# Kernel tuning notes

Hardware: AMD Instinct MI355X
Metric: run time of the kernel (lower is better)

Reference implementation:

```python
import jax
import jax.numpy as jnp
from jax import lax

D_MODEL = 2048
BATCH = 4
SEQ = 2048
DEPTH = 4
DEC_BATCH = 128
DEC_SEQ = 8
PAST_LEN = 16384

W_GLA = 3 * D_MODEL // 8
W_LRU = 3 * D_MODEL // 8
W_RET = D_MODEL - W_GLA - W_LRU
H_GLA = 4
DV_GLA = W_GLA // H_GLA
DK_GLA = DV_GLA // 2
GLA_RANK = 16
GLA_TAU = 16.0
H_LRU = 8
BLK_LRU = W_LRU // H_LRU
LRU_CONV = 4
LRU_C = 8.0
H_RET = 4
DK_RET = W_RET // H_RET
DV_RET = W_RET // H_RET
ROPE_BASE = 10000.0
D_FF = 5632
FFN_CONV = 3
CHUNK = 64
EPS = 1e-6
IN_SIZES = (H_GLA * DK_GLA, H_GLA * DK_GLA, W_GLA, GLA_RANK, W_GLA, W_LRU, W_LRU, W_RET, W_RET, W_RET, W_RET)
N_IN = sum(IN_SIZES)


def _rmsnorm(x, g):
    xf = x.astype(jnp.float32)
    y = xf * lax.rsqrt(jnp.mean(xf * xf, axis=-1, keepdims=True) + EPS)
    return y.astype(x.dtype) * g


def _head_rmsnorm(o, g):
    y = o * lax.rsqrt(jnp.mean(o * o, axis=-1, keepdims=True) + EPS)
    B, T, H, Dv = o.shape
    return y.reshape(B, T, H * Dv) * g.astype(jnp.float32)


def _split_cols(z, sizes):
    outs = []
    off = 0
    for s in sizes:
        outs.append(z[..., off:off + s])
        off += s
    return outs


def _causal_dwconv(x, buf, w, b):
    K = w.shape[0]
    T = x.shape[1]
    xe = jnp.concatenate([buf.astype(x.dtype), x], axis=1)
    y = xe[:, 0:T] * w[0] + b
    for k in range(1, K):
        y = y + xe[:, k:k + T] * w[k]
    return y, xe[:, T:]


def _chunk_len(T):
    return CHUNK if T % CHUNK == 0 else T


def _to_chunks(a, C):
    B, T, H, X = a.shape
    return a.reshape(B, T // C, C, H, X).transpose(1, 0, 3, 2, 4)


def _from_chunks(a):
    N, B, H, C, X = a.shape
    return a.transpose(1, 0, 3, 2, 4).reshape(B, N * C, H, X)


def _rope(x, pos):
    half = x.shape[-1] // 2
    freqs = ROPE_BASE ** (-jnp.arange(half, dtype=jnp.float32) / half)
    ang = pos.astype(jnp.float32)[:, None] * freqs[None, :]
    cos = jnp.cos(ang)[None, :, None, :]
    sin = jnp.sin(ang)[None, :, None, :]
    x1 = x[..., :half].astype(jnp.float32)
    x2 = x[..., half:].astype(jnp.float32)
    return jnp.concatenate([x1 * cos - x2 * sin, x1 * sin + x2 * cos], axis=-1).astype(x.dtype)


def _gla(q, k, v, log_a, S0):
    T = q.shape[1]
    C = _chunk_len(T)
    f32 = jnp.float32
    causal = jnp.tril(jnp.ones((C, C), dtype=bool))[:, :, None]

    def step(S, inp):
        qc, kc, vc, ac = inp
        b = jnp.cumsum(ac, axis=2)
        diff = b[:, :, :, None, :] - b[:, :, None, :, :]
        decay = jnp.exp(jnp.where(causal, diff, -jnp.inf))
        att = jnp.einsum('bhtd,bhsd,bhtsd->bhts', qc, kc, decay)
        o = jnp.einsum('bhts,bhsv->bhtv', att, vc) + jnp.einsum('bhtd,bhdv->bhtv', qc * jnp.exp(b), S)
        b_last = b[:, :, -1:, :]
        S = jnp.exp(b_last[:, :, 0, :])[..., None] * S + jnp.einsum('bhsd,bhsv->bhdv', kc * jnp.exp(b_last - b), vc)
        return S, o

    xs = (_to_chunks(q.astype(f32), C), _to_chunks(k.astype(f32), C), _to_chunks(v.astype(f32), C), _to_chunks(log_a.astype(f32), C))
    S, o = lax.scan(step, S0.astype(f32), xs)
    return _from_chunks(o), S.astype(S0.dtype)


def _retention(q, k, v, S0):
    T = q.shape[1]
    H = q.shape[2]
    C = _chunk_len(T)
    f32 = jnp.float32
    log_g = jnp.log1p(-jnp.exp2(-5.0 - jnp.arange(H, dtype=f32)))
    idx = jnp.arange(C, dtype=f32)
    rel = idx[:, None] - idx[None, :]
    decay_in = jnp.where(rel[None] >= 0, jnp.exp(jnp.maximum(rel, 0.0)[None] * log_g[:, None, None]), 0.0)
    q_dec = jnp.exp((idx + 1.0)[None, :] * log_g[:, None])[None, :, :, None]
    k_dec = jnp.exp((C - 1.0 - idx)[None, :] * log_g[:, None])[None, :, :, None]
    c_dec = jnp.exp(C * log_g)[None, :, None, None]

    def step(S, inp):
        qc, kc, vc = inp
        att = jnp.einsum('bhtd,bhsd->bhts', qc, kc) * decay_in[None]
        o = jnp.einsum('bhts,bhsv->bhtv', att, vc) + jnp.einsum('bhtd,bhdv->bhtv', qc, S) * q_dec
        S = c_dec * S + jnp.einsum('bhsd,bhsv->bhdv', kc * k_dec, vc)
        return S, o

    xs = (_to_chunks(q.astype(f32), C), _to_chunks(k.astype(f32), C), _to_chunks(v.astype(f32), C))
    S, o = lax.scan(step, S0.astype(f32), xs)
    return _from_chunks(o), S.astype(S0.dtype)


def _lin_combine(left, right):
    a1, b1 = left
    a2, b2 = right
    return a1 * a2, a2 * b1 + b2


def _rglru(xc, h0, w_a, b_a, w_x, b_x, lam):
    B, T, W = xc.shape
    f32 = jnp.float32
    xf = xc.astype(f32)
    xb = xf.reshape(B, T, H_LRU, W // H_LRU)
    r = jax.nn.sigmoid(jnp.einsum('bthi,hij->bthj', xb, w_a.astype(f32)).reshape(B, T, W) + b_a.astype(f32))
    i = jax.nn.sigmoid(jnp.einsum('bthi,hij->bthj', xb, w_x.astype(f32)).reshape(B, T, W) + b_x.astype(f32))
    log_a = -LRU_C * r * jax.nn.softplus(-lam.astype(f32))
    a = jnp.exp(log_a)
    u = jnp.sqrt(-jnp.expm1(2.0 * log_a)) * (i * xf)
    u = u.at[:, 0].add(a[:, 0] * h0.astype(f32))
    _, h = lax.associative_scan(_lin_combine, (a, u), axis=1)
    return h, h[:, -1].astype(h0.dtype)


def _token_mixers(hn, pos, S_gla, S_ret, h_lru, buf_lru, w_in, gla_w_alpha, gla_b_alpha, gla_norm_g,
                  lru_conv_w, lru_conv_b, lru_w_a, lru_b_a, lru_w_x, lru_b_x, lru_lambda, ret_norm_g, w_out):
    B, T, _ = hn.shape
    f32 = jnp.float32
    z = hn @ w_in
    gq, gk, gv, g_lr, g_gate, l_x, l_gate, rq, rk, rv, r_gate = _split_cols(z, IN_SIZES)
    q = gq.reshape(B, T, H_GLA, DK_GLA) * (DK_GLA ** -0.5)
    k = gk.reshape(B, T, H_GLA, DK_GLA)
    v = gv.reshape(B, T, H_GLA, DV_GLA)
    log_a = jax.nn.log_sigmoid((g_lr @ gla_w_alpha + gla_b_alpha).astype(f32)) / GLA_TAU
    o, S_gla = _gla(q, k, v, log_a.reshape(B, T, H_GLA, DK_GLA), S_gla)
    o_gla = _head_rmsnorm(o, gla_norm_g) * jax.nn.silu(g_gate.astype(f32))
    xc, buf_lru = _causal_dwconv(l_x, buf_lru, lru_conv_w, lru_conv_b)
    h, h_lru = _rglru(xc, h_lru, lru_w_a, lru_b_a, lru_w_x, lru_b_x, lru_lambda)
    o_lru = h * jax.nn.gelu(l_gate.astype(f32))
    q = _rope(rq.reshape(B, T, H_RET, DK_RET), pos) * (DK_RET ** -0.5)
    k = _rope(rk.reshape(B, T, H_RET, DK_RET), pos)
    v = rv.reshape(B, T, H_RET, DV_RET)
    o, S_ret = _retention(q, k, v, S_ret)
    o_ret = _head_rmsnorm(o, ret_norm_g) * jax.nn.silu(r_gate.astype(f32))
    mixed = jnp.concatenate([o_gla, o_lru, o_ret], axis=-1).astype(hn.dtype)
    return mixed @ w_out, S_gla, S_ret, h_lru, buf_lru


def _conv_ffn(hn, buf, w_up, conv_w, conv_b, w_down):
    up = hn @ w_up
    u, buf = _causal_dwconv(up, buf, conv_w, conv_b)
    gate = u[..., :D_FF]
    val = u[..., D_FF:]
    return (jax.nn.silu(gate) * val) @ w_down, buf


def _run_group(x, c, start, st_gla, st_ret, st_lru, st_lru_conv, st_ffn_conv,
               norm1_g, norm2_g, final_g, w_ada, b_ada, w_in, gla_w_alpha, gla_b_alpha, gla_norm_g,
               lru_conv_w, lru_conv_b, lru_w_a, lru_b_a, lru_w_x, lru_b_x, lru_lambda, ret_norm_g, w_out,
               ffn_w_up, ffn_conv_w, ffn_conv_b, ffn_w_down):
    T = x.shape[1]
    pos = start + jnp.arange(T, dtype=jnp.int32)
    n_gla, n_ret, n_lru, n_lconv, n_fconv = [], [], [], [], []
    c_act = jax.nn.silu(c)
    for l in range(DEPTH):
        mod = c_act @ w_ada[l] + b_ada[l]
        sh1, sc1, g1, sh2, sc2, g2 = jnp.split(mod, 6, axis=-1)
        hn = _rmsnorm(x, norm1_g[l]) * (1 + sc1[:, None]) + sh1[:, None]
        m, S_gla, S_ret, h_lru, b_lru = _token_mixers(
            hn, pos, st_gla[l], st_ret[l], st_lru[l], st_lru_conv[l], w_in[l], gla_w_alpha[l], gla_b_alpha[l],
            gla_norm_g[l], lru_conv_w[l], lru_conv_b[l], lru_w_a[l], lru_b_a[l], lru_w_x[l], lru_b_x[l],
            lru_lambda[l], ret_norm_g[l], w_out[l])
        x = x + g1[:, None] * m
        hn = _rmsnorm(x, norm2_g[l]) * (1 + sc2[:, None]) + sh2[:, None]
        f, b_ffn = _conv_ffn(hn, st_ffn_conv[l], ffn_w_up[l], ffn_conv_w[l], ffn_conv_b[l], ffn_w_down[l])
        x = x + g2[:, None] * f
        n_gla.append(S_gla)
        n_ret.append(S_ret)
        n_lru.append(h_lru)
        n_lconv.append(b_lru)
        n_fconv.append(b_ffn)
    y = _rmsnorm(x, final_g)
    return y, jnp.stack(n_gla), jnp.stack(n_ret), jnp.stack(n_lru), jnp.stack(n_lconv), jnp.stack(n_fconv)


def setup_inputs(seed: int = 0) -> dict:
    key = jax.random.key(seed)
    ks = jax.random.split(key, 32)
    f32 = jnp.float32
    D = D_MODEL

    def nrm(k, shape, scale):
        return jax.random.normal(k, shape, f32) * scale

    a_c = jax.random.uniform(ks[24], (DEPTH, W_LRU), f32, 0.9, 0.999)
    a0 = a_c ** (1.0 / LRU_C)
    return {
        'x_prompt': nrm(ks[0], (BATCH, SEQ, D), 1.0),
        'x_sample': nrm(ks[1], (DEC_BATCH, DEC_SEQ, D), 1.0),
        'state_gla': nrm(ks[2], (DEPTH, DEC_BATCH, H_GLA, DK_GLA, DV_GLA), 1.0),
        'state_ret': nrm(ks[3], (DEPTH, DEC_BATCH, H_RET, DK_RET, DV_RET), 1.0),
        'state_lru': nrm(ks[4], (DEPTH, DEC_BATCH, W_LRU), 0.5),
        'state_lru_conv': nrm(ks[5], (DEPTH, DEC_BATCH, LRU_CONV - 1, W_LRU), 1.0),
        'state_ffn_conv': nrm(ks[6], (DEPTH, DEC_BATCH, FFN_CONV - 1, 2 * D_FF), 1.0),
        'c_prompt': nrm(ks[7], (BATCH, D), 1.0),
        'c_sample': nrm(ks[8], (DEC_BATCH, D), 1.0),
        'norm1_g': 1.0 + nrm(ks[9], (DEPTH, D), 0.02),
        'norm2_g': 1.0 + nrm(ks[10], (DEPTH, D), 0.02),
        'final_g': 1.0 + nrm(ks[11], (D,), 0.02),
        'w_ada': nrm(ks[12], (DEPTH, D, 6 * D), 0.5 * D ** -0.5),
        'b_ada': nrm(ks[13], (DEPTH, 6 * D), 0.02),
        'w_in': nrm(ks[14], (DEPTH, D, N_IN), D ** -0.5),
# ... rest of the reference not shown
```

## Files before the change

### kernel.hip

```cpp
#include <hip/hip_runtime.h>
#include <cstdio>
#include <cstdint>
#include <cmath>
namespace cfg {
constexpr int D = 2048, BATCH = 4, SEQ = 2048, DEPTH = 4, DEC_BATCH = 128, DEC_SEQ = 8, PAST = 16384;
constexpr int W_GLA = 768, W_LRU = 768, W_RET = 512;
constexpr int H_GLA = 4, DV_GLA = 192, DK_GLA = 96, GLA_RANK = 16;
constexpr int H_LRU = 8, BLK_LRU = 96;
constexpr float LRU_C = 8.0f;
constexpr int H_RET = 4, DK_RET = 128, DV_RET = 128;
constexpr int D_FF = 5632;
constexpr int N_IN = 5904;
constexpr int MP = BATCH * SEQ, MS = DEC_BATCH * DEC_SEQ, M = MP + MS, NSEQ = BATCH + DEC_BATCH;
constexpr int Z_GQ = 0, Z_GK = 384, Z_GV = 768, Z_GLR = 1536, Z_GG = 1552, Z_LX = 2320, Z_LG = 3088, Z_RQ = 3856, Z_RK = 4368, Z_RV = 4880, Z_RG = 5392;
enum { I_XP = 0, I_XS, I_SGLA, I_SRET, I_SLRU, I_SLCONV, I_SFCONV, I_CP, I_CS, I_N1G, I_N2G, I_FG, I_WADA, I_BADA, I_WIN, I_GWA, I_GBA, I_GNG, I_LCW, I_LCB, I_LWA, I_LBA, I_LWX, I_LBX, I_LLAM, I_RNG, I_WOUT, I_WUP, I_FCW, I_FCB, I_WDOWN, N_INPUTS };
constexpr size_t O_YP = 0;
constexpr size_t O_YS = O_YP + (size_t)MP * D;
constexpr size_t O_GLA_P = O_YS + (size_t)MS * D;
constexpr size_t O_RET_P = O_GLA_P + (size_t)DEPTH * BATCH * H_GLA * DK_GLA * DV_GLA;
constexpr size_t O_LRU_P = O_RET_P + (size_t)DEPTH * BATCH * H_RET * DK_RET * DV_RET;
constexpr size_t O_LCONV_P = O_LRU_P + (size_t)DEPTH * BATCH * W_LRU;
constexpr size_t O_FCONV_P = O_LCONV_P + (size_t)DEPTH * BATCH * 3 * W_LRU;
constexpr size_t O_GLA_S = O_FCONV_P + (size_t)DEPTH * BATCH * 2 * 2 * D_FF;
constexpr size_t O_RET_S = O_GLA_S + (size_t)DEPTH * DEC_BATCH * H_GLA * DK_GLA * DV_GLA;
// ... 952 lines not shown
                bf16_t gv[32];
#pragma unroll
                for (int tt = 0; tt < 32; ++tt) gv[tt] = zg[(size_t)(32 * qh + tt) * ZLD];
#pragma unroll
                for (int tt = 0; tt < 32; ++tt) { const int t = 32 * qh + tt; hc = LA[t * 96 + ch] * hc + U[t * 96 + ch]; mo[(size_t)t * D] = f2bf(hc * gelu_t(bf2f(gv[tt]))); }
                if (pc == NCH - 1 && qh == 1) F.out[O_LRU_P + ((size_t)l * BATCH + pb) * W_LRU + g * 96 + ch] = hc; }
        }
    } else if (MODE == 1) {
        if (act) {
            bf16_t gv[32]; float h0v[4];
#pragma unroll
            for (int tt = 0; tt < 32; ++tt) gv[tt] = zg[(size_t)(32 * qh + tt) * ZLD];
#pragma unroll
            for (int sg = 0; sg < 4; ++sg) h0v[sg] = P.slru[(size_t)((rc - MP / 64) * 8 + 4 * qh + sg) * W_LRU + g * 96 + ch];
#pragma unroll
            for (int sg = 0; sg < 4; ++sg) { const int seg = 4 * qh + sg; const int bs = (rc - MP / 64) * 8 + seg; const size_t si = (size_t)bs * W_LRU + g * 96 + ch;
                float hc = h0v[sg];
#pragma unroll
                for (int tt = 0; tt < 8; ++tt) { const int t = 8 * seg + tt; hc = LA[t * 96 + ch] * hc + U[t * 96 + ch]; mo[(size_t)t * D] = f2bf(hc * gelu_t(bf2f(gv[8 * sg + tt]))); }
                F.out[O_LRU_S + (size_t)l * DEC_BATCH * W_LRU + si] = hc; } }
    }
    hbar(H, lane);
}

__device__ __forceinline__ void lru_out_unit(Frame& F, Half& H, const LP& P, int l, int rc, int g) {
    const int lane = fresh_lane(), wid = fresh_s(F.wave) & 3, tid = wid * 64 + lane;
    LAS float* PH = (LAS float*)H.lds;
    const int ch = tid % 96, qh = tid / 96; const bool act = tid < 192; const int pb = rc / NCH, pc = rc % NCH; const size_t row0 = (size_t)rc * 64;
    unsigned wv[32]; bf16_t gv[32]; float hs = 0.f;
    if (act) { const unsigned* ag = ((const unsigned*)(F.ws + fwo((unsigned)(WS_LAG >> 8)))) + (row0 + 32 * qh) * W_LRU + g * 96 + ch;
        const bf16_t* zg = ((bf16_t*)(F.ws + fwo((unsigned)(WS_Z >> 8)))) + (row0 + 32 * qh) * ZLD + F_LG + g * 96 + ch;
#pragma unroll
        for (int tt = 0; tt < 32; ++tt) { wv[tt] = ag[(size_t)tt * W_LRU]; gv[tt] = zg[(size_t)tt * ZLD]; }
        hs = ((float*)(F.ws + fwo((unsigned)(WS_LHS >> 8))))[((size_t)(pb * NCH + pc)) * W_LRU + g * 96 + ch];
        if (qh == 0) { float Pp = 1.f, Hh = 0.f;
#pragma unroll
            for (int tt = 0; tt < 32; ++tt) { const float a = __builtin_amdgcn_exp2f(__builtin_bit_cast(float, wv[tt] << 16)); Hh = a * Hh + __builtin_bit_cast(float, wv[tt] & 0xffff0000u); Pp *= a; }
            PH[ch * 2] = Pp; PH[ch * 2 + 1] = Hh; } }
    hbar(H, lane);
    if (act) { float hc = hs; if (qh == 1) hc = PH[ch * 2] * hc + PH[ch * 2 + 1];
        bf16_t* mo = ((bf16_t*)(F.ws + fwo((unsigned)(WS_MIX >> 8)))) + (row0 + 32 * qh) * D + W_GLA + g * 96 + ch;
#pragma unroll
        for (int tt = 0; tt < 32; ++tt) { hc = __builtin_amdgcn_exp2f(__builtin_bit_cast(float, wv[tt] << 16)) * hc + __builtin_bit_cast(float, wv[tt] & 0xffff0000u); mo[(size_t)tt * D] = f2bf(hc * gelu_t(bf2f(gv[tt]))); }
        if (pc == NCH - 1 && qh == 1) F.out[O_LRU_P + ((size_t)l * BATCH + pb) * W_LRU + g * 96 + ch] = hc; }
    hbar(H, lane);
}

constexpr int U_PG = BATCH * NCH * 4;
constexpr int U_PL = BATCH * NCH * 8;
constexpr int U_SG = DEC_BATCH * 4;
constexpr int U_SL = (MS / 64) * 8;
__device__ __forceinline__ LP make_lp(Frame& F, int l) {
    LP P; P.gwa = INP(I_GWA) + (size_t)l * GLA_RANK * 384; P.gba = INP(I_GBA) + (size_t)l * 384; P.gng = INP(I_GNG) + (size_t)l * W_GLA; P.rng = INP(I_RNG) + (size_t)l * W_RET;
    P.lcw = INP(I_LCW) + (size_t)l * 4 * W_LRU; P.lcb = INP(I_LCB) + (size_t)l * W_LRU; P.lba = INP(I_LBA) + (size_t)l * W_LRU; P.lbx = INP(I_LBX) + (size_t)l * W_LRU;
    P.spl = ((float*)(F.ws + fwo((unsigned)(WS_SPL >> 8)))) + (size_t)l * W_LRU;
    P.sgla = INP(I_SGLA); P.sret = INP(I_SRET); P.slru = INP(I_SLRU) + (size_t)l * DEC_BATCH * W_LRU; P.slconv = INP(I_SLCONV) + (size_t)l * DEC_BATCH * 3 * W_LRU;
    return P;
}
#ifndef UMASK
#define UMASK 0xFF
#endif
#define UM(k) ((F.umask >> (k)) & 1)
#define HUNIT_LOOP(NU_, OFF_, BODY_) do { for (int r = (int)(((unsigned)wk + (unsigned)NW - (unsigned)((OFF_) % NW)) % (unsigned)NW); r < (NU_); r += NW) { BODY_; } } while (0)
__device__ __forceinline__ void phase_ma(Frame& F, Half& H, int l) {
    const LP P = make_lp(F, l); const int NW = 2 * F.G, wk = 2 * (int)blockIdx.x + H.hid;
    if (UM(5)) HUNIT_LOOP(U_PL, 0, (lru_unit<0, false>(F, H, P, l, r >> 3, r & 7)));
    if (UM(0)) HUNIT_LOOP(U_SG, U_PL, mix_sample_unit<0>(F, H, P, l, r >> 2, r & 3));
    if (UM(1)) HUNIT_LOOP(U_SG, U_PL + U_SG, mix_sample_unit<1>(F, H, P, l, r >> 2, r & 3));
    if (UM(3)) HUNIT_LOOP(U_PG, U_PL + 2 * U_SG, (mix_prompt_unit<0, 0>(F, H, P, l, r / (NCH * 4), (r >> 2) % NCH, r & 3)));
    if (UM(4)) HUNIT_LOOP(U_PG, U_PL + 2 * U_SG + U_PG, (mix_prompt_unit<1, 0>(F, H, P, l, r / (NCH * 4), (r >> 2) % NCH, r & 3)));
    if (UM(2)) HUNIT_LOOP(U_SL, U_PL + 2 * U_SG + 2 * U_PG, (lru_unit<1, true>(F, H, P, l, MP / 64 + (r >> 3), r & 7)));
}
__device__ __forceinline__ void phase_mc(Frame& F, Half& H, int l) {
    const LP P = make_lp(F, l); const int NW = 2 * F.G, wk = 2 * (int)blockIdx.x + H.hid;
    if (UM(6)) HUNIT_LOOP(U_PG, 0, (mix_prompt_unit<0, 1>(F, H, P, l, r / (NCH * 4), (r >> 2) % NCH, r & 3)));
    if (UM(7)) HUNIT_LOOP(U_PG, U_PG, (mix_prompt_unit<1, 1>(F, H, P, l, r / (NCH * 4), (r >> 2) % NCH, r & 3)));
    if (UM(2)) HUNIT_LOOP(U_PL, 2 * U_PG, lru_out_unit(F, H, P, l, r >> 3, r & 7));
}
template <int KIND> __device__ __forceinline__ void mb_item(Frame& F, int l, int it) {
    typedef MK<KIND> K; constexpr int DK = K::DK, DV = K::DV, NQ = KIND ? 2 : 1, QPR = DK / (4 * NQ);
    const int dq = it % QPR, j = (it / QPR) % DV, h = (it / (QPR * DV)) % 4, b = it / (QPR * DV * 4); const int d0 = 4 * NQ * dq;
    const bf16_t* DS = KIND ? ((bf16_t*)(F.ws + fwo((unsigned)(WS_DSR >> 8)))) : ((bf16_t*)(F.ws + fwo((unsigned)(WS_DSG >> 8)))); bf16_t* SS = KIND ? ((bf16_t*)(F.ws + fwo((unsigned)(WS_SSR >> 8)))) : ((bf16_t*)(F.ws + fwo((unsigned)(WS_SSG >> 8))));
    f32x4 S[NQ]; f32x4 cdec = {0.f, 0.f, 0.f, 0.f}; if (KIND) { const float e = fexp(64.f * ret_logg(h)); cdec = (f32x4){e, e, e, e}; }
#pragma unroll
    for (int q = 0; q < NQ; ++q) S[q] = (f32x4){0.f, 0.f, 0.f, 0.f};
    const float* DECp = ((float*)(F.ws + fwo((unsigned)(WS_DECG >> 8))));
#pragma unroll 1
    for (int c0 = 0; c0 < NCH; c0 += 16) { u32x2 ds[16][NQ]; f32x4 dc[16];
#pragma unroll
        for (int k = 0; k < 16; ++k) { const size_t ub = (size_t)(b * NCH + c0 + k) * 4 + h; dc[k] = KIND ? cdec : *(const f32x4*)(DECp + ub * DK + d0);
#pragma unroll
            for (int q = 0; q < NQ; ++q) ds[k][q] = __builtin_nontemporal_load((const u32x2*)(DS + ub * (size_t)(DV * DK) + (size_t)j * DK + d0 + 4 * q)); }
#pragma unroll
        for (int k = 0; k < 16; ++k) { const size_t ub = (size_t)(b * NCH + c0 + k) * 4 + h; const size_t e = ub * (size_t)(DV * DK) + (size_t)j * DK + d0;
#pragma unroll
            for (int q = 0; q < NQ; ++q) { *(u32x2*)(SS + e + 4 * q) = (u32x2){cvt_pk(S[q][0], S[q][1]), cvt_pk(S[q][2], S[q][3])};
                const f32x4 dv = {__builtin_bit_cast(float, ds[k][q].x << 16), __builtin_bit_cast(float, ds[k][q].x & 0xffff0000u), __builtin_bit_cast(float, ds[k][q].y << 16), __builtin_bit_cast(float, ds[k][q].y & 0xffff0000u)};
                S[q] = dc[k] * S[q] + dv; } } }
    float* o = F.out + (KIND ? O_RET_P : O_GLA_P) + (((size_t)l * BATCH + b) * 4 + h) * (size_t)(DK * DV) + j;
#pragma unroll
    for (int q = 0; q < NQ; ++q)
#pragma unroll
        for (int i = 0; i < 4; ++i) o[(size_t)(d0 + 4 * q + i) * DV] = S[q][i];
}
__device__ __forceinline__ void phase_mb(Frame& F, int l) {
    constexpr int NG_ = BATCH * 4 * DV_GLA * (DK_GLA / 4), NR_ = BATCH * 4 * DV_RET * (DK_RET / 8), NL_ = BATCH * W_LRU;
    const int gt = (int)blockIdx.x * NTHR + fresh_s(F.wave) * 64 + fresh_lane(), NGT = F.G * NTHR;
    for (int it = gt; it < NG_ + NR_ + NL_; it += NGT) {
        if (it < NG_) mb_item<0>(F, l, it);
        else if (it < NG_ + NR_) mb_item<1>(F, l, it - NG_);
        else { const int r = it - NG_ - NR_, b = r / W_LRU, ch = r % W_LRU; float hc = 0.f;
            const float* lab = ((float*)(F.ws + fwo((unsigned)(WS_LAB >> 8)))); float* lhs = ((float*)(F.ws + fwo((unsigned)(WS_LHS >> 8)))); f32x2 ab[NCH];
#pragma unroll
            for (int c = 0; c < NCH; ++c) ab[c] = *(const f32x2*)(lab + ((size_t)(b * NCH + c) * W_LRU + ch) * 2);
#pragma unroll
            for (int c = 0; c < NCH; ++c) { lhs[(size_t)(b * NCH + c) * W_LRU + ch] = hc; hc = ab[c].x * hc + ab[c].y; } }
    }
}
__device__ __forceinline__ void phase_fx(Frame& F, int l) {
    const int gt = (int)blockIdx.x * NTHR + fresh_s(F.wave) * 64 + fresh_lane(), NGT = F.G * NTHR;
    const float* cw = INP(I_FCW) + (size_t)l * 3 * 2 * D_FF; const float* cb = INP(I_FCB) + (size_t)l * 2 * D_FF;
    for (int it = gt; it < (MP / 256) * (D_FF / 4); it += NGT) { const int pm = it / (D_FF / 4), f = 4 * (it % (D_FF / 4)), pn = f >> 7, cc = f & 127;
        const float* R1 = ((float*)(F.ws + fwo((unsigned)(WS_RAW >> 8)))) + (size_t)pm * 4 * (2 * D_FF) + pn * 256 + cc;
        if ((pm & 7) != 0) { const float* R0 = R1 - 4 * (2 * D_FF);
            f32x4 ug[2], uv[2];
#pragma unroll
            for (int p = 0; p < 2; ++p) { const int col = p * D_FF + f;
                const f32x4 xm2 = *(const f32x4*)(R0 + 2 * (2 * D_FF) + p * 128), xm1 = *(const f32x4*)(R0 + 3 * (2 * D_FF) + p * 128), x0 = *(const f32x4*)(R1 + p * 128), x1 = *(const f32x4*)(R1 + (2 * D_FF) + p * 128);
                const f32x4 w0 = *(const f32x4*)(cw + col), w1 = *(const f32x4*)(cw + 2 * D_FF + col), w2 = *(const f32x4*)(cw + 4 * D_FF + col), bb = *(const f32x4*)(cb + col);
                const f32x4 u0 = w0 * xm2 + w1 * xm1 + w2 * x0 + bb, u1 = w0 * xm1 + w1 * x0 + w2 * x1 + bb;
                if (p == 0) { ug[0] = u0; ug[1] = u1; } else { uv[0] = u0; uv[1] = u1; } }
            bf16_t* hp = ((bf16_t*)(F.ws + fwo((unsigned)(WS_H >> 8)))) + ((size_t)pm * 256) * D_FF + f;
#pragma unroll
            for (int r = 0; r < 2; ++r) *(u32x2*)(hp + (size_t)r * D_FF) = (u32x2){cvt_pk(siluf(ug[r][0]) * uv[r][0], siluf(ug[r][1]) * uv[r][1]), cvt_pk(siluf(ug[r][2]) * uv[r][2], siluf(ug[r][3]) * uv[r][3])}; }
        if ((pm & 7) == 7) { const int b = pm >> 3;
#pragma unroll
            for (int p = 0; p < 2; ++p)
#pragma unroll
                for (int k = 0; k < 2; ++k) *(f32x4*)(F.out + O_FCONV_P + (((size_t)l * BATCH + b) * 2 + k) * (2 * D_FF) + p * D_FF + f) = *(const f32x4*)(R1 + (size_t)(2 + k) * (2 * D_FF) + p * 128); }
    }
    const float* sb = INP(I_SFCONV) + (size_t)l * DEC_BATCH * 2 * 2 * D_FF; const float* RS = ((float*)(F.ws + fwo((unsigned)(WS_RAWS >> 8))));
    for (int it = gt; it < DEC_BATCH * (D_FF / 4); it += NGT) { const int bs = it / (D_FF / 4), f = 4 * (it % (D_FF / 4)); f32x4 ug[2], uv[2];
#pragma unroll
        for (int p = 0; p < 2; ++p) { const int col = p * D_FF + f;
            const f32x4 b0 = *(const f32x4*)(sb + ((size_t)bs * 2 + 0) * (2 * D_FF) + col), b1 = *(const f32x4*)(sb + ((size_t)bs * 2 + 1) * (2 * D_FF) + col), x0 = *(const f32x4*)(RS + ((size_t)bs * 2 + 0) * (2 * D_FF) + col), x1 = *(const f32x4*)(RS + ((size_t)bs * 2 + 1) * (2 * D_FF) + col);
            const f32x4 w0 = *(const f32x4*)(cw + col), w1 = *(const f32x4*)(cw + 2 * D_FF + col), w2 = *(const f32x4*)(cw + 4 * D_FF + col), bb = *(const f32x4*)(cb + col);
            const f32x4 u0 = w0 * b0 + w1 * b1 + w2 * x0 + bb, u1 = w0 * b1 + w1 * x0 + w2 * x1 + bb;
            if (p == 0) { ug[0] = u0; ug[1] = u1; } else { uv[0] = u0; uv[1] = u1; } }
        bf16_t* hp = ((bf16_t*)(F.ws + fwo((unsigned)(WS_H >> 8)))) + ((size_t)MP + 8 * bs) * D_FF + f;
#pragma unroll
        for (int r = 0; r < 2; ++r) *(u32x2*)(hp + (size_t)r * D_FF) = (u32x2){cvt_pk(siluf(ug[r][0]) * uv[r][0], siluf(ug[r][1]) * uv[r][1]), cvt_pk(siluf(ug[r][2]) * uv[r][2], siluf(ug[r][3]) * uv[r][3])}; }
}

constexpr int AD_RSW = 400, AD_RSA = 272, AD_WB = 64 * AD_RSW, AD_AB = 144 * AD_RSA, AD_A0 = 2 * AD_WB;
static_assert(AD_A0 + 2 * AD_AB <= MISC_OFF && 4 * 27 * 64 * 16 <= MISC_OFF, "adaln_direct LDS");
__device__ __forceinline__ void ad_load_w(f32x4 (&r)[6], const float* wp, int ck) {
    const float* q = wp + (size_t)ck * 64 * (6 * D);
#pragma unroll
    for (int p = 0; p < 2; ++p)
#pragma unroll
        for (int i = 0; i < 3; ++i) r[p * 3 + i] = __builtin_nontemporal_load((const f32x4*)(q + (size_t)p * 32 * (6 * D) + 64 * i));
}
__device__ __forceinline__ void ad_write_w(const f32x4 (&r)[6], LAS unsigned char* wl) {
#pragma unroll
    for (int p = 0; p < 2; ++p)
#pragma unroll
        for (int i = 0; i < 3; ++i) *(LAS u32x2*)(wl + p * 32 * AD_RSW + i * 128) = (u32x2){cvt_pk(r[p * 3 + i][0], r[p * 3 + i][1]), cvt_pk(r[p * 3 + i][2], r[p * 3 + i][3])};
}
__device__ __forceinline__ void ad_load_a(u32x4 (&r)[5], const bf16_t* CA, int sa, int tid) {
#pragma unroll
    for (int j = 0; j < 5; ++j) { const int v = tid + 512 * j; r[j] = (u32x4){0u, 0u, 0u, 0u}; if (v < 144 * 16) r[j] = *(const u32x4*)(CA + (size_t)(v >> 4) * D + 128 * sa + 8 * (v & 15)); }
}
__device__ __forceinline__ void ad_write_a(const u32x4 (&r)[5], LAS unsigned char* ab, int tid) {
#pragma unroll
    for (int j = 0; j < 5; ++j) { const int v = tid + 512 * j; if (v < 144 * 16) *(LAS u32x4*)(ab + (v >> 4) * AD_RSA + (v & 15) * 16) = r[j]; }
}
__device__ __forceinline__ void ad_compute(f32x4 (&acc)[9][3], LAS const unsigned char* wb, LAS const unsigned char* ab, int kofs, int kh, int wq, int fr, int fq) {
    bf16x8 b[3];
#pragma unroll
    for (int t = 0; t < 3; ++t) b[t] = tr_frag<AD_RSW>(wb, 32 * kh, 16 * (3 * wq + t), fr, fq);
#pragma unroll
    for (int mt = 0; mt < 9; ++mt) { const bf16x8 a = row_frag(ab, AD_RSA, 16 * mt + fr, kofs + 8 * fq);
#pragma unroll
        for (int t = 0; t < 3; ++t) acc[mt][t] = mma(b[t], a, acc[mt][t]); }
}
__device__ __forceinline__ void adaln_direct(Frame& F) {
    const int lane = fresh_lane(), wave = fresh_s(F.wave), tid = wave * 64 + lane, fr = lane & 15, fq = lane >> 4, kh = wave >> 2, wq = wave & 3;
    const bf16_t* CA = ((bf16_t*)(F.ws + fwo((unsigned)(WS_CACT >> 8)))); float* MOD = ((float*)(F.ws + fwo((unsigned)(WS_MOD >> 8)))); const float* bias = INP(I_BADA);
    LAS unsigned char* lds = F.lds;
    for (int st = (int)blockIdx.x; st < MODLD / 192; st += F.G) {
        const int l = st / (6 * D / 192), n0 = (st % (6 * D / 192)) * 192;
        const float* W = INP(I_WADA) + (size_t)l * D * (6 * D) + n0;
        f32x4 acc[9][3];
#pragma unroll
        for (int mt = 0; mt < 9; ++mt)
#pragma unroll
            for (int t = 0; t < 3; ++t) acc[mt][t] = (f32x4){0.f, 0.f, 0.f, 0.f};
        f32x4 w0[6], w1[6]; u32x4 ar[5];
        const float* wp = W + (size_t)(4 * wave + (lane >> 4)) * (6 * D) + 4 * (lane & 15); LAS unsigned char* wl = lds + (4 * wave + (lane >> 4)) * AD_RSW + (lane & 15) * 8;
        ad_load_a(ar, CA, 0, tid); ad_load_w(w0, wp, 0); ad_load_w(w1, wp, 1);
        ad_write_a(ar, lds + AD_A0, tid); ad_load_a(ar, CA, 1, tid);
#pragma unroll 1
        for (int sa = 0; sa < D / 128; ++sa) {
            LAS unsigned char* ab = lds + AD_A0 + (sa & 1) * AD_AB; LAS unsigned char* abn = lds + AD_A0 + ((sa + 1) & 1) * AD_AB;
            ad_write_w(w0, wl);
            asm volatile("s_waitcnt lgkmcnt(0)" ::: "memory"); __syncthreads();
            ad_load_w(w0, wp, min(2 * sa + 2, D / 64 - 1));
            ad_compute(acc, lds, ab, 32 * kh, kh, wq, fr, fq);
            ad_write_w(w1, wl + AD_WB); ad_write_a(ar, abn, tid);
            asm volatile("s_waitcnt lgkmcnt(0)" ::: "memory"); __syncthreads();
            ad_load_w(w1, wp, min(2 * sa + 3, D / 64 - 1)); ad_load_a(ar, CA, min(sa + 2, D / 128 - 1), tid);
            ad_compute(acc, lds + AD_WB, ab, 64 + 32 * kh, kh, wq, fr, fq);
        }
        __syncthreads();
        if (kh == 1) {
#pragma unroll
            for (int mt = 0; mt < 9; ++mt)
#pragma unroll
                for (int t = 0; t < 3; ++t) *(LAS f32x4*)(lds + (size_t)(((wq * 27 + mt * 3 + t) * 64 + lane) * 16)) = acc[mt][t]; }
        asm volatile("s_waitcnt lgkmcnt(0)" ::: "memory"); __syncthreads();
        if (kh == 0) {
#pragma unroll
            for (int t = 0; t < 3; ++t) { const int col = l * 6 * D + n0 + 16 * (3 * wq + t) + 4 * fq; const f32x4 bb = *(const f32x4*)(bias + col);
#pragma unroll
                for (int mt = 0; mt < 9; ++mt) { const int m = 16 * mt + fr; const f32x4 o = acc[mt][t] + *(const LAS f32x4*)(lds + (size_t)(((wq * 27 + mt * 3 + t) * 64 + lane) * 16)) + bb;
                    if (m < NSEQ) *(f32x4*)(MOD + (size_t)m * MODLD + col) = o; } } }
        __syncthreads();
    }
}

struct Args { const float* in[N_INPUTS]; float* out; unsigned char* ws; int ph_lo, ph_hi, umask, pad; };
#ifndef G2_SPLIT
#define G2_SPLIT 4
#endif
#ifndef G4_SPLIT
#define G4_SPLIT 4
#endif
#ifndef DBG_KEEPNORM
#define DBG_KEEPNORM 0
#endif
#ifndef WGM_G1
#define WGM_G1 12
#endif
#ifndef WGM_G3
#define WGM_G3 12
#endif
constexpr int CW_PAN = 16384;
constexpr int PH_PER_LAYER = 10, PH_TOTAL = 2 + DEPTH * PH_PER_LAYER + 1;
__global__ void __launch_bounds__(NTHR, 2) mega(Args args) {
    extern __shared__ __attribute__((aligned(16))) unsigned char lds[];
    Frame F;
    F.lds = (LAS unsigned char*)lds; F.MISC = (volatile LAS unsigned*)(F.lds + MISC_OFF);
    F.wave = __builtin_amdgcn_readfirstlane((int)threadIdx.x >> 6); asm volatile("" : "+s"(F.wave)); F.G = gridDim.x; F.gw = (int)blockIdx.x * NWAVES + F.wave; F.NGW = F.G * NWAVES;
    F.inp = args.in; F.umask = args.umask;
    F.out = args.out; unsigned char* ws = args.ws; F.ws = ws;
    if (threadIdx.x < 64) F.MISC[threadIdx.x] = 0u;
    Half H; H.hid = F.wave >> 2; H.lds = F.lds + H.hid * HALF_LDS; H.cnt = (LAS unsigned*)(F.lds + MISC_OFF) + 16 + 16 * H.hid; H.tgt = 0u;
    __syncthreads();
    const int lo = args.ph_lo, hi = args.ph_hi;
    const bool one = (hi - lo) > 1;
    XcdBarrier bar; bar.bar = (unsigned*)(ws + WS_CTL) + CW_BAR; bar.x = 0; bar.st = nullptr;
    if (one) bar = xcd_barrier_post((unsigned*)(ws + WS_CTL) + CW_BAR, F.MISC + 8, threadIdx.x == 0);
#ifndef PMASK
#define PMASK 0xFFFF
#endif
#define PM(k) (((PMASK) >> (k)) & 1)
#ifndef DUPMASK
#define DUPMASK 0
#endif
#define REP(k) _Pragma("unroll 1") for (int rep_ = 0; rep_ < 1 + (((DUPMASK) >> (k)) & 1); ++rep_)
#define IN(k) (lo <= (k) && (k) < hi)
#define SEAM(k) do { if (IN(k) && IN((k) + 1)) xcd_barrier(bar, F.wave == 0 && fresh_lane() == 0); } while (0)
    if (PM(0) && IN(0)) REP(0) { p0_prologue(F); } SEAM(0);
#if ADA_DIRECT
    if (PM(1) && IN(1)) REP(1) adaln_direct(F);
#else
    if (PM(1) && IN(1)) REP(1) { pg8::Gemm g{((bf16_t*)(F.ws + fwo((unsigned)(WS_CACT >> 8)))), ((bf16_t*)(F.ws + fwo((unsigned)(WS_WADA >> 8)))), 256, MODLD, D, D}; pg8::StaticOrder S; S.init(256, MODLD, F.G, (int)blockIdx.x, D / 64); EpiMod E{((float*)(F.ws + fwo((unsigned)(WS_MOD >> 8)))), INP(I_BADA)};
        pg8::gemm_phase<EpiMod, pg8::StaticOrder, true, true>(F.lds, g, S, E, F.wave); }
#endif
    SEAM(1);
    constexpr int fusedn = 0;
#pragma unroll 1
    for (int l = 0; l < DEPTH; ++l) {
        const int p0 = 2 + l * PH_PER_LAYER; const int mo = l * 6 * D;
        if (l == 0 || !fusedn || DBG_KEEPNORM) { if (PM(2) && IN(p0 + 0)) REP(2) norm_phase(F, INP(I_N1G) + l * D, mo + 0 * D, mo + 1 * D, l > 0, l == 0 ? INP(I_XP) : nullptr, l == 0 ? INP(I_XS) : nullptr); SEAM(p0 + 0); }
        if (PM(3) && IN(p0 + 1)) REP(3) { pg8::Gemm g{((bf16_t*)(F.ws + fwo((unsigned)(WS_HN >> 8)))), ((bf16_t*)(F.ws + fwo((unsigned)(WS_WIN >> 8)))) + (size_t)l * ZLD * D, M, ZLD, D, D}; pg8::StaticOrder S; S.init(M, ZLD, F.G, (int)blockIdx.x, D / 64, 1, 0, WGM_G1); EpiZ E{((bf16_t*)(F.ws + fwo((unsigned)(WS_Z >> 8)))), ZLD};
            pg8::gemm_phase<EpiZ, pg8::StaticOrder, true, true>(F.lds, g, S, E, F.wave); steal_transposes(F, qcap(l, 28, I_IN + I_OUT)); } SEAM(p0 + 1);
        if (PM(4) && IN(p0 + 2)) REP(4) phase_ma(F, H, l); SEAM(p0 + 2);
        if (PM(5) && IN(p0 + 3)) REP(5) phase_mb(F, l); SEAM(p0 + 3);
        if (PM(6) && IN(p0 + 4)) REP(6) phase_mc(F, H, l); SEAM(p0 + 4);
        if (PM(7) && IN(p0 + 5)) { pg8::Gemm g{((bf16_t*)(F.ws + fwo((unsigned)(WS_MIX >> 8)))), ((bf16_t*)(F.ws + fwo((unsigned)(WS_WOUT >> 8)))) + (size_t)l * D * D, M, D, D, D}; ResOrder S{F.G, (int)blockIdx.x, D / 64, D / SPLIT}; EpiResGate E{((float*)(F.ws + fwo((unsigned)(WS_X >> 8)))), ((float*)(F.ws + fwo((unsigned)(WS_MOD >> 8)))), ((float*)(F.ws + fwo((unsigned)(WS_PART >> 8)))), mo + 2 * D, D / SPLIT, (F.umask & 0x100) ? (float*)(F.ws + fwo((unsigned)(WS_Z >> 8))) : nullptr, l == 0 ? INP(I_XP) : nullptr, l == 0 ? INP(I_XS) : nullptr,
                NormP{INP(I_N2G) + l * D, ((float*)(F.ws + fwo((unsigned)(WS_MOD >> 8)))), mo + 3 * D, mo + 4 * D, ((bf16_t*)(F.ws + fwo((unsigned)(WS_HN >> 8)))), nullptr, ((float*)(F.ws + fwo((unsigned)(WS_PART >> 8)))), (unsigned*)(F.ws + WS_CTL) + CW_PAN + ((l * 2 + 0) * 36) * 64, (unsigned*)(F.ws + WS_CTL) + 2, (LAS unsigned*)(F.lds + HALO_OFF), fusedn}};
            pg8::gemm_phase<EpiResGate, ResOrder, true, true>(F.lds, g, S, E, F.wave); steal_transposes(F, qcap(l, 35, I_IN + I_OUT + I_UP)); } SEAM(p0 + 5);
        if (!fusedn || DBG_KEEPNORM) { if (PM(2) && IN(p0 + 6)) REP(2) norm_phase(F, INP(I_N2G) + l * D, mo + 3 * D, mo + 4 * D, true, nullptr, nullptr); SEAM(p0 + 6); }
        if (PM(9) && IN(p0 + 7)) REP(9) { pg8::Gemm g{((bf16_t*)(F.ws + fwo((unsigned)(WS_HN >> 8)))), ((bf16_t*)(F.ws + fwo((unsigned)(WS_WUP >> 8)))) + (size_t)l * 2 * D_FF * D, M, 2 * D_FF, D, D}; pg8::StaticOrder S; S.init(M, 2 * D_FF, F.G, (int)blockIdx.x, D / 64, 1, 0, WGM_G3);
            EpiConvFfn E{((bf16_t*)(F.ws + fwo((unsigned)(WS_H >> 8)))), ((float*)(F.ws + fwo((unsigned)(WS_RAW >> 8)))), INP(I_FCW) + (size_t)l * 3 * 2 * D_FF, INP(I_FCB) + (size_t)l * 2 * D_FF, ((float*)(F.ws + fwo((unsigned)(WS_RAWS >> 8)))), F.out + O_FCONV_S + (size_t)l * DEC_BATCH * 2 * 2 * D_FF, (LAS float*)(F.lds + HALO_OFF), (F.umask & 0x800) ? 1 : 0};
            pg8::gemm_phase<EpiConvFfn, pg8::StaticOrder, true, true>(F.lds, g, S, E, F.wave); steal_transposes(F, qcap(l, 82, PER_L4)); } SEAM(p0 + 7);
        if (PM(10) && IN(p0 + 8)) REP(10) phase_fx(F, l); SEAM(p0 + 8);
        if (PM(11) && IN(p0 + 9)) { pg8::Gemm g{((bf16_t*)(F.ws + fwo((unsigned)(WS_H >> 8)))), ((bf16_t*)(F.ws + fwo((unsigned)(WS_WDOWN >> 8)))) + (size_t)l * D * D_FF, M, D, D_FF, D_FF}; ResOrder S{F.G, (int)blockIdx.x, D_FF / 64, D_FF / SPLIT}; EpiResGate E{((float*)(F.ws + fwo((unsigned)(WS_X >> 8)))), ((float*)(F.ws + fwo((unsigned)(WS_MOD >> 8)))), ((float*)(F.ws + fwo((unsigned)(WS_PART >> 8)))), mo + 5 * D, D_FF / SPLIT, (F.umask & 0x100) ? (float*)(F.ws + fwo((unsigned)(WS_Z >> 8))) : nullptr, nullptr, nullptr,
                NormP{l + 1 < DEPTH ? INP(I_N1G) + (l + 1) * D : INP(I_FG), ((float*)(F.ws + fwo((unsigned)(WS_MOD >> 8)))), l + 1 < DEPTH ? mo + 6 * D : -1, mo + 7 * D, ((bf16_t*)(F.ws + fwo((unsigned)(WS_HN >> 8)))), F.out + O_YP, ((float*)(F.ws + fwo((unsigned)(WS_PART >> 8)))), (unsigned*)(F.ws + WS_CTL) + CW_PAN + ((l * 2 + 1) * 36) * 64, (unsigned*)(F.ws + WS_CTL) + 2, (LAS unsigned*)(F.lds + HALO_OFF), fusedn}};
            pg8::gemm_phase<EpiResGate, ResOrder, true, true>(F.lds, g, S, E, F.wave); steal_transposes(F, qcap(l, 100, PER_L4 + I_IN)); } SEAM(p0 + 9);
    }
    if (!fusedn || DBG_KEEPNORM) { if (PM(12) && IN(PH_TOTAL - 1)) REP(12) final_norm_phase(F); }
#undef IN
#undef SEAM
}

#ifndef HDUPMASK
#define HDUPMASK 0
#endif
#ifndef HDUPUNITS
#define HDUPUNITS 0xFF
#endif
static void run(void* const* d_in, float* out, void* d_ws, size_t ws_size, hipStream_t stream, int multi) {
    static int grid = 0;
    if (grid == 0) {
        int dev = 0, cus = 0, per_cu = 0;
        if (ws_size < WS_END) { fprintf(stderr, "kernel_launch: workspace too small: %zu < %zu\n", ws_size, (size_t)WS_END); grid = -1; return; }
        if (hipGetDevice(&dev) != hipSuccess || hipDeviceGetAttribute(&cus, hipDeviceAttributeMultiprocessorCount, dev) != hipSuccess) { grid = -1; return; }
        if (hipFuncSetAttribute((const void*)mega, hipFuncAttributeMaxDynamicSharedMemorySize, LDS_BYTES) != hipSuccess) { fprintf(stderr, "kernel_launch: hipFuncSetAttribute failed\n"); grid = -1; return; }
        if (hipOccupancyMaxActiveBlocksPerMultiprocessor(&per_cu, (const void*)mega, NTHR, LDS_BYTES) != hipSuccess || per_cu < 1) { fprintf(stderr, "kernel_launch: occupancy query says %d blocks/CU\n", per_cu); (void)hipGetLastError(); grid = -1; return; }
        grid = cus;
    }
    if (grid < 0) return;
    (void)hipMemsetAsync((char*)d_ws + WS_CTL, 0, CTL_ZERO_BYTES, stream);
    Args a{}; for (int i = 0; i < N_INPUTS; ++i) a.in[i] = (const float*)d_in[i];
    a.out = out; a.ws = (unsigned char*)d_ws; a.umask = 0xFF;
    if (!multi) { a.ph_lo = 0; a.ph_hi = PH_TOTAL; hipLaunchKernelGGL(mega, dim3(grid), dim3(NTHR), LDS_BYTES, stream, a); }
    else for (int p = 0; p < PH_TOTAL; ++p) { a.ph_lo = p; a.ph_hi = p + 1; hipLaunchKernelGGL(mega, dim3(grid), dim3(NTHR), LDS_BYTES, stream, a);
        static const int tmap[10] = {2, 3, 4, 5, 6, 7, 2, 9, 10, 11}; const int ty = p == 0 ? 0 : (p == 1 ? 1 : (p == PH_TOTAL - 1 ? 12 : tmap[(p - 2) % 10]));
        if ((HDUPMASK >> ty) & 1) { a.umask = HDUPUNITS; hipLaunchKernelGGL(mega, dim3(grid), dim3(NTHR), LDS_BYTES, stream, a); a.umask = 0xFF; hipLaunchKernelGGL(mega, dim3(grid), dim3(NTHR), LDS_BYTES, stream, a); } }
}
}
#ifndef FK_MULTI
#define FK_MULTI 0
#endif
extern "C" void kernel_launch(void* const* d_in, const int* in_sizes, int n_in, void* d_out, int out_size, void* d_ws, size_t ws_size, hipStream_t stream) {
    if (n_in != cfg::N_INPUTS || (size_t)out_size != cfg::O_END) { fprintf(stderr, "kernel_launch: unexpected n_in %d / out_size %d\n", n_in, out_size); return; }
    fk::run(d_in, (float*)d_out, d_ws, ws_size, stream, FK_MULTI);
}
```

Measured before the change: 5.217 ms.

## Split adaLN GEMM waves over M instead of K, triple-buffer weight loads

```diff
diff --git a/kernel.hip b/kernel.hip
--- a/kernel.hip
+++ b/kernel.hip
@@ -1128,8 +1128,8 @@
         for (int r = 0; r < 2; ++r) *(u32x2*)(hp + (size_t)r * D_FF) = (u32x2){cvt_pk(siluf(ug[r][0]) * uv[r][0], siluf(ug[r][1]) * uv[r][1]), cvt_pk(siluf(ug[r][2]) * uv[r][2], siluf(ug[r][3]) * uv[r][3])}; }
 }
 
-constexpr int AD_RSW = 400, AD_RSA = 272, AD_WB = 64 * AD_RSW, AD_AB = 144 * AD_RSA, AD_A0 = 2 * AD_WB;
-static_assert(AD_A0 + 2 * AD_AB <= MISC_OFF && 4 * 27 * 64 * 16 <= MISC_OFF, "adaln_direct LDS");
+constexpr int AD_RSW = 400, AD_RSA = 144, AD_WB = 64 * AD_RSW, AD_AB = 144 * AD_RSA, AD_A0 = 2 * AD_WB;
+static_assert(AD_A0 + 2 * AD_AB <= MISC_OFF, "adaln_direct LDS");
 __device__ __forceinline__ void ad_load_w(f32x4 (&r)[6], const float* wp, int ck) {
     const float* q = wp + (size_t)ck * 64 * (6 * D);
 #pragma unroll
@@ -1143,64 +1143,54 @@
 #pragma unroll
         for (int i = 0; i < 3; ++i) *(LAS u32x2*)(wl + p * 32 * AD_RSW + i * 128) = (u32x2){cvt_pk(r[p * 3 + i][0], r[p * 3 + i][1]), cvt_pk(r[p * 3 + i][2], r[p * 3 + i][3])};
 }
-__device__ __forceinline__ void ad_load_a(u32x4 (&r)[5], const bf16_t* CA, int sa, int tid) {
-#pragma unroll
-    for (int j = 0; j < 5; ++j) { const int v = tid + 512 * j; r[j] = (u32x4){0u, 0u, 0u, 0u}; if (v < 144 * 16) r[j] = *(const u32x4*)(CA + (size_t)(v >> 4) * D + 128 * sa + 8 * (v & 15)); }
-}
-__device__ __forceinline__ void ad_write_a(const u32x4 (&r)[5], LAS unsigned char* ab, int tid) {
-#pragma unroll
-    for (int j = 0; j < 5; ++j) { const int v = tid + 512 * j; if (v < 144 * 16) *(LAS u32x4*)(ab + (v >> 4) * AD_RSA + (v & 15) * 16) = r[j]; }
-}
-__device__ __forceinline__ void ad_compute(f32x4 (&acc)[9][3], LAS const unsigned char* wb, LAS const unsigned char* ab, int kofs, int kh, int wq, int fr, int fq) {
-    bf16x8 b[3];
-#pragma unroll
-    for (int t = 0; t < 3; ++t) b[t] = tr_frag<AD_RSW>(wb, 32 * kh, 16 * (3 * wq + t), fr, fq);
-#pragma unroll
-    for (int mt = 0; mt < 9; ++mt) { const bf16x8 a = row_frag(ab, AD_RSA, 16 * mt + fr, kofs + 8 * fq);
-#pragma unroll
-        for (int t = 0; t < 3; ++t) acc[mt][t] = mma(b[t], a, acc[mt][t]); }
+__device__ __forceinline__ void ad_load_a(u32x4 (&r)[3], const bf16_t* CA, int c, int tid) {
+#pragma unroll
+    for (int j = 0; j < 3; ++j) { const int v = tid + 512 * j; r[j] = (u32x4){0u, 0u, 0u, 0u}; if (v < 144 * 8) r[j] = *(const u32x4*)(CA + (size_t)(v >> 3) * D + 64 * c + 8 * (v & 7)); }
+}
+__device__ __forceinline__ void ad_write_a(const u32x4 (&r)[3], LAS unsigned char* ab, int tid) {
+#pragma unroll
+    for (int j = 0; j < 3; ++j) { const int v = tid + 512 * j; if (v < 144 * 8) *(LAS u32x4*)(ab + (v >> 3) * AD_RSA + (v & 7) * 16) = r[j]; }
+}
+__device__ __forceinline__ void ad_compute(f32x4 (&acc)[5][3], LAS const unsigned char* wb, LAS const unsigned char* ab, int kofs, int mg, int ng, int fr, int fq) {
+#pragma unroll
+    for (int ks = 0; ks < 2; ++ks) { bf16x8 b[3];
+#pragma unroll
+        for (int t = 0; t < 3; ++t) b[t] = tr_frag<AD_RSW>(wb, 32 * ks, 16 * (3 * ng + t), fr, fq);
+#pragma unroll
+        for (int mt = 0; mt < 5; ++mt) { if (mt == 4 && mg == 1) continue; const bf16x8 a = row_frag(ab, AD_RSA, 16 * (5 * mg + mt) + fr, kofs + 32 * ks + 8 * fq);
+#pragma unroll
+            for (int t = 0; t < 3; ++t) acc[mt][t] = mma(b[t], a, acc[mt][t]); } }
 }
 __device__ __forceinline__ void adaln_direct(Frame& F) {
-    const int lane = fresh_lane(), wave = fresh_s(F.wave), tid = wave * 64 + lane, fr = lane & 15, fq = lane >> 4, kh = wave >> 2, wq = wave & 3;
+    const int lane = fresh_lane(), wave = fresh_s(F.wave), tid = wave * 64 + lane, fr = lane & 15, fq = lane >> 4, mg = wave >> 2, ng = wave & 3;
     const bf16_t* CA = ((bf16_t*)(F.ws + fwo((unsigned)(WS_CACT >> 8)))); float* MOD = ((float*)(F.ws + fwo((unsigned)(WS_MOD >> 8)))); const float* bias = INP(I_BADA);
     LAS unsigned char* lds = F.lds;
     for (int st = (int)blockIdx.x; st < MODLD / 192; st += F.G) {
         const int l = st / (6 * D / 192), n0 = (st % (6 * D / 192)) * 192;
         const float* W = INP(I_WADA) + (size_t)l * D * (6 * D) + n0;
-        f32x4 acc[9][3];
-#pragma unroll
-        for (int mt = 0; mt < 9; ++mt)
+        f32x4 acc[5][3];
+#pragma unroll
+        for (int mt = 0; mt < 5; ++mt)
 #pragma unroll
             for (int t = 0; t < 3; ++t) acc[mt][t] = (f32x4){0.f, 0.f, 0.f, 0.f};
-        f32x4 w0[6], w1[6]; u32x4 ar[5];
+        f32x4 w0[6], w1[6], w2[6]; u32x4 ar[3];
         const float* wp = W + (size_t)(4 * wave + (lane >> 4)) * (6 * D) + 4 * (lane & 15); LAS unsigned char* wl = lds + (4 * wave + (lane >> 4)) * AD_RSW + (lane & 15) * 8;
-        ad_load_a(ar, CA, 0, tid); ad_load_w(w0, wp, 0); ad_load_w(w1, wp, 1);
+        ad_load_a(ar, CA, 0, tid); ad_load_w(w0, wp, 0); ad_load_w(w1, wp, 1); ad_load_w(w2, wp, 2);
         ad_write_a(ar, lds + AD_A0, tid); ad_load_a(ar, CA, 1, tid);
+        constexpr int NC = D / 64;
+#define AD_SLOT(WS_, J_) { const int c = 6 * i + (J_); if (c < NC) { \
+            ad_write_w(WS_, wl + ((J_) & 1) * AD_WB); \
+            asm volatile("s_waitcnt lgkmcnt(0)" ::: "memory"); __syncthreads(); \
+            ad_write_a(ar, lds + AD_A0 + (((J_) + 1) & 1) * AD_AB, tid); \
+            ad_load_w(WS_, wp, min(c + 3, NC - 1)); ad_load_a(ar, CA, min(c + 2, NC - 1), tid); \
+            ad_compute(acc, lds + ((J_) & 1) * AD_WB, lds + AD_A0 + ((J_) & 1) * AD_AB, 0, mg, ng, fr, fq); } }
 #pragma unroll 1
-        for (int sa = 0; sa < D / 128; ++sa) {
-            LAS unsigned char* ab = lds + AD_A0 + (sa & 1) * AD_AB; LAS unsigned char* abn = lds + AD_A0 + ((sa + 1) & 1) * AD_AB;
-            ad_write_w(w0, wl);
-            asm volatile("s_waitcnt lgkmcnt(0)" ::: "memory"); __syncthreads();
-            ad_load_w(w0, wp, min(2 * sa + 2, D / 64 - 1));
-            ad_compute(acc, lds, ab, 32 * kh, kh, wq, fr, fq);
-            ad_write_w(w1, wl + AD_WB); ad_write_a(ar, abn, tid);
-            asm volatile("s_waitcnt lgkmcnt(0)" ::: "memory"); __syncthreads();
-            ad_load_w(w1, wp, min(2 * sa + 3, D / 64 - 1)); ad_load_a(ar, CA, min(sa + 2, D / 128 - 1), tid);
-            ad_compute(acc, lds + AD_WB, ab, 64 + 32 * kh, kh, wq, fr, fq);
-        }
-        __syncthreads();
-        if (kh == 1) {
-#pragma unroll
-            for (int mt = 0; mt < 9; ++mt)
-#pragma unroll
-                for (int t = 0; t < 3; ++t) *(LAS f32x4*)(lds + (size_t)(((wq * 27 + mt * 3 + t) * 64 + lane) * 16)) = acc[mt][t]; }
-        asm volatile("s_waitcnt lgkmcnt(0)" ::: "memory"); __syncthreads();
-        if (kh == 0) {
-#pragma unroll
-            for (int t = 0; t < 3; ++t) { const int col = l * 6 * D + n0 + 16 * (3 * wq + t) + 4 * fq; const f32x4 bb = *(const f32x4*)(bias + col);
-#pragma unroll
-                for (int mt = 0; mt < 9; ++mt) { const int m = 16 * mt + fr; const f32x4 o = acc[mt][t] + *(const LAS f32x4*)(lds + (size_t)(((wq * 27 + mt * 3 + t) * 64 + lane) * 16)) + bb;
-                    if (m < NSEQ) *(f32x4*)(MOD + (size_t)m * MODLD + col) = o; } } }
+        for (int i = 0; i < (NC + 5) / 6; ++i) { AD_SLOT(w0, 0) AD_SLOT(w1, 1) AD_SLOT(w2, 2) AD_SLOT(w0, 3) AD_SLOT(w1, 4) AD_SLOT(w2, 5) }
+#undef AD_SLOT
+#pragma unroll
+        for (int t = 0; t < 3; ++t) { const int col = l * 6 * D + n0 + 16 * (3 * ng + t) + 4 * fq; const f32x4 bb = *(const f32x4*)(bias + col);
+#pragma unroll
+            for (int mt = 0; mt < 5; ++mt) { const int m = 16 * (5 * mg + mt) + fr; if (m < NSEQ) *(f32x4*)(MOD + (size_t)m * MODLD + col) = acc[mt][t] + bb; } }
         __syncthreads();
     }
 }
```

New measurement: 5.187 ms. Within noise of the previous version (-0.6%).
